# Kernel optimization log

Measured on AMD Instinct MI355X. Metric: run time of the kernel, lower is better.

Reference implementation:

```python
"""Hybrid bidirectional encoder trunk with Hymba-style parallel head groups.

Each of the DEPTH layers applies:
  one combined input projection of the (post-normalised) residual stream whose columns are
  partitioned into a bidirectional chunkwise mLSTM head group and a multi-head latent
  attention (MLA) head group -> per-group transforms -> concat -> one output projection
  -> DeepNorm post-LayerNorm -> gated MLP with a centred depthwise conv (ConvFFN)
  -> DeepNorm post-LayerNorm.
16 learned meta tokens are prepended to every sequence and dropped from the outputs.

Inputs : x_prompt (BATCH, SEQ, D_MODEL), x_sample (DEC_BATCH, DEC_SEQ, D_MODEL), weights.
Outputs: (y_prompt (BATCH, SEQ, D_MODEL), y_sample (DEC_BATCH, DEC_SEQ, D_MODEL)).
"""
import jax, jax.numpy as jnp
from jax import lax

D_MODEL = 2048
BATCH = 4
SEQ = 4096
DEPTH = 4
DEC_BATCH = 8
DEC_SEQ = 4096

N_META = 16
ML_HEADS = 4
ML_HEAD_DIM = 256
ML_WIDTH = ML_HEADS * ML_HEAD_DIM
ML_CHUNK = 64
META_PAD = ML_CHUNK - N_META
N_GATES = 4 * ML_HEADS
I_GATE_BIAS = 0.0
F_GATE_BIAS = 3.0
MLA_HEADS = 8
Q_LORA = 512
KV_LORA = 256
QK_NOPE = 128
QK_ROPE = 64
V_HEAD = 128
MLA_WIDTH = MLA_HEADS * V_HEAD
ROPE_THETA = 10000.0
ATTN_BLOCK = 128
MIX_WIDTH = ML_WIDTH + MLA_WIDTH
IN_COLS = 4 * ML_WIDTH + N_GATES + Q_LORA + KV_LORA + QK_ROPE
IN_SPLITS = (ML_WIDTH, 2 * ML_WIDTH, 3 * ML_WIDTH, 4 * ML_WIDTH,
             4 * ML_WIDTH + N_GATES,
             4 * ML_WIDTH + N_GATES + Q_LORA,
             4 * ML_WIDTH + N_GATES + Q_LORA + KV_LORA)
D_FF = 5632
CONV_W = 3
ALPHA = (2 * DEPTH) ** 0.25
BETA = (8 * DEPTH) ** -0.25
EPS = 1e-5
NEG = -1e30


def _layer_norm(x, g, b):
    xf = x.astype(jnp.float32)
    mu = jnp.mean(xf, axis=-1, keepdims=True)
    var = jnp.mean(jnp.square(xf - mu), axis=-1, keepdims=True)
    y = (xf - mu) * lax.rsqrt(var + EPS) * g.astype(jnp.float32) + b.astype(jnp.float32)
    return y.astype(x.dtype)


def _rms_norm(x, g):
    xf = x.astype(jnp.float32)
    y = xf * lax.rsqrt(jnp.mean(jnp.square(xf), axis=-1, keepdims=True) + EPS) * g.astype(jnp.float32)
    return y.astype(x.dtype)


def _rope_tables(seqlen):
    inv_freq = ROPE_THETA ** (-jnp.arange(0, QK_ROPE, 2, dtype=jnp.float32) / QK_ROPE)
    ang = jnp.arange(seqlen, dtype=jnp.float32)[:, None] * inv_freq[None, :]
    return jnp.cos(ang), jnp.sin(ang)


def _rope(x, cos, sin):
    half = QK_ROPE // 2
    xf = x.astype(jnp.float32)
    x1, x2 = xf[..., :half], xf[..., half:]
    return jnp.concatenate([x1 * cos - x2 * sin, x1 * sin + x2 * cos], axis=-1).astype(x.dtype)


def _mlstm_scan(q, k, v, log_i, log_f):
    bsz, nh, plen, dh = q.shape
    n_chunks = plen // ML_CHUNK

    def to_chunks(a):
        a = a.reshape(a.shape[:2] + (n_chunks, ML_CHUNK) + a.shape[3:])
        return jnp.moveaxis(a, 2, 0)

    lower = jnp.tril(jnp.ones((ML_CHUNK, ML_CHUNK), dtype=bool))

    def step(carry, inp):
        c_state, n_state, m_state = carry
        qc, kc, vc, lic, lfc = inp
        b = jnp.cumsum(lfc, axis=-1)
        d_mat = b[..., :, None] - b[..., None, :] + lic[..., None, :]
        d_mat = jnp.where(lower, d_mat, -jnp.inf)
        m_inter = b + m_state[..., None]
        m_t = jnp.maximum(m_inter, jnp.max(d_mat, axis=-1))
        w_inter = jnp.exp(m_inter - m_t)
        s = jnp.einsum('bhtd,bhsd->bhts', qc, kc) * jnp.exp(d_mat - m_t[..., None])
        num = (w_inter[..., None] * jnp.einsum('bhtd,bhde->bhte', qc, c_state)
               + jnp.einsum('bhts,bhse->bhte', s, vc))
        den = w_inter * jnp.einsum('bhtd,bhd->bht', qc, n_state) + jnp.sum(s, axis=-1)
        h = num / jnp.maximum(jnp.abs(den), jnp.exp(-m_t))[..., None]
        b_last = b[..., -1]
        g = b_last[..., None] - b + lic
        m_new = jnp.maximum(b_last + m_state, jnp.max(g, axis=-1))
        a = jnp.exp(b_last + m_state - m_new)
        w = jnp.exp(g - m_new[..., None])
        c_new = a[..., None, None] * c_state + jnp.einsum('bhs,bhsd,bhse->bhde', w, kc, vc)
        n_new = a[..., None] * n_state + jnp.einsum('bhs,bhsd->bhd', w, kc)
        return (c_new, n_new, m_new), h

    init = (jnp.zeros((bsz, nh, dh, dh), jnp.float32),
            jnp.zeros((bsz, nh, dh), jnp.float32),
            jnp.zeros((bsz, nh), jnp.float32))
    _, h = lax.scan(step, init, (to_chunks(q), to_chunks(k), to_chunks(v),
                                 to_chunks(log_i), to_chunks(log_f)))
    return jnp.moveaxis(h, 0, 2).reshape(bsz, nh, plen, dh)


def _mlstm_group(u_q, u_k, u_v, u_o, u_gate, b_gate, norm_g):
    bsz, seqlen, _ = u_q.shape
    f32 = jnp.float32

    def heads(a):
        return a.astype(f32).reshape(bsz, seqlen, ML_HEADS, ML_HEAD_DIM).transpose(0, 2, 1, 3)

    def pad(a, value=0.0):
        widths = ((0, 0), (0, 0), (META_PAD, 0)) + ((0, 0),) * (a.ndim - 3)
        return jnp.pad(a, widths, constant_values=value)

    def flip(a):
        return jnp.flip(a, axis=2)

    q = pad(heads(u_q))
    k = pad(heads(u_k) * ML_HEAD_DIM ** -0.5)
    v = pad(heads(u_v))
    gates = (u_gate.astype(f32) + b_gate.astype(f32)).transpose(0, 2, 1)
    i_fw, f_fw, i_bw, f_bw = jnp.split(gates, 4, axis=1)
    h_fw = _mlstm_scan(q, k, v, pad(i_fw, NEG), pad(jax.nn.log_sigmoid(f_fw)))
    h_bw = flip(_mlstm_scan(flip(q), flip(k), flip(v),
                            flip(pad(i_bw, NEG)), flip(pad(jax.nn.log_sigmoid(f_bw)))))
    h = (h_fw + h_bw)[:, :, META_PAD:]
    mu = jnp.mean(h, axis=-1, keepdims=True)
    var = jnp.mean(jnp.square(h - mu), axis=-1, keepdims=True)
    h = (h - mu) * lax.rsqrt(var + EPS) * norm_g.astype(f32).reshape(ML_HEADS, 1, ML_HEAD_DIM)
    h = h.transpose(0, 2, 1, 3).reshape(bsz, seqlen, ML_WIDTH)
    return (jax.nn.sigmoid(u_o.astype(f32)) * h).astype(u_o.dtype)


def _mla_group(u_dq, u_dkv, u_kr, q_norm_g, kv_norm_g, w_uq, w_ukv, cos, sin):
    bsz, seqlen, _ = u_dq.shape
    q = (_rms_norm(u_dq, q_norm_g) @ w_uq).reshape(bsz, seqlen, MLA_HEADS, QK_NOPE + QK_ROPE)
    q_nope = q[..., :QK_NOPE]
    q_rope = _rope(q[..., QK_NOPE:], cos[:, None, :], sin[:, None, :])
    kv = (_rms_norm(u_dkv, kv_norm_g) @ w_ukv).reshape(bsz, seqlen, MLA_HEADS, QK_NOPE + V_HEAD)
    k_nope, v = kv[..., :QK_NOPE], kv[..., QK_NOPE:]
    k_rope = _rope(u_kr, cos, sin)
    scale = (QK_NOPE + QK_ROPE) ** -0.5

    def attend(blk):
        qn, qr = blk
        s = (jnp.einsum('bthd,bshd->bhts', qn, k_nope)
             + jnp.einsum('bthd,bsd->bhts', qr, k_rope))
        p = jax.nn.softmax(s.astype(jnp.float32) * scale, axis=-1).astype(v.dtype)
        return jnp.einsum('bhts,bshd->bthd', p, v)

    o_meta = attend((q_nope[:, :N_META], q_rope[:, :N_META]))
    n_real = seqlen - N_META
    n_blocks = n_real // ATTN_BLOCK

    def to_blocks(a):
        a = a[:, N_META:].reshape((bsz, n_blocks, ATTN_BLOCK) + a.shape[2:])
        return jnp.moveaxis(a, 1, 0)

    o_real = lax.map(attend, (to_blocks(q_nope), to_blocks(q_rope)))
    o_real = jnp.moveaxis(o_real, 0, 1).reshape(bsz, n_real, MLA_HEADS, V_HEAD)
    return jnp.concatenate([o_meta, o_real], axis=1).reshape(bsz, seqlen, MLA_WIDTH)


def _dwconv(g, w, b):
    seqlen = g.shape[1]
    half = CONV_W // 2
    gp = jnp.pad(g, ((0, 0), (half, half), (0, 0)))
    out = gp[:, 0:seqlen] * w[0]
    for j in range(1, CONV_W):
        out = out + gp[:, j:j + seqlen] * w[j]
    return out + b


def _layer(h, cos, sin, w_in, b_gate, ml_norm_g, q_norm_g, kv_norm_g, w_uq, w_ukv, w_out,
           ln1_g, ln1_b, w_up, conv_w, conv_b, w_down, ln2_g, ln2_b):
    u = h @ w_in
    u_q, u_k, u_v, u_o, u_gate, u_dq, u_dkv, u_kr = jnp.split(u, IN_SPLITS, axis=-1)
    mix = jnp.concatenate([
        _mlstm_group(u_q, u_k, u_v, u_o, u_gate, b_gate, ml_norm_g),
        _mla_group(u_dq, u_dkv, u_kr, q_norm_g, kv_norm_g, w_uq, w_ukv, cos, sin),
    ], axis=-1) @ w_out
    h = _layer_norm(ALPHA * h + mix, ln1_g, ln1_b)
    gate, val = jnp.split(h @ w_up, 2, axis=-1)
    ffn = (jax.nn.silu(_dwconv(gate, conv_w, conv_b)) * val) @ w_down
    return _layer_norm(ALPHA * h + ffn, ln2_g, ln2_b)


def _trunk(x, meta_tokens, params):
    bsz = x.shape[0]
    meta = jnp.broadcast_to(meta_tokens.astype(x.dtype)[None], (bsz, N_META, D_MODEL))
    h = jnp.concatenate([meta, x], axis=1)
    cos, sin = _rope_tables(h.shape[1])
    for l in range(DEPTH):
        h = _layer(h, cos, sin, *[p[l] for p in params])
    return h[:, N_META:]


def setup_inputs(seed: int = 0) -> dict:
    key = jax.random.key(seed)
    ks = jax.random.split(key, 24)

    def nrm(k, shape, scale):
        return jax.random.normal(k, shape, jnp.float32) * scale

    gate_offset = jnp.repeat(jnp.array([I_GATE_BIAS, F_GATE_BIAS, I_GATE_BIAS, F_GATE_BIAS],
                                       jnp.float32), ML_HEADS)
    return {
        'x_prompt': nrm(ks[0], (BATCH, SEQ, D_MODEL), 1.0),
        'x_sample': nrm(ks[1], (DEC_BATCH, DEC_SEQ, D_MODEL), 1.0),
        'meta_tokens': nrm(ks[2], (N_META, D_MODEL), 1.0),
        'w_in': nrm(ks[3], (DEPTH, D_MODEL, IN_COLS), D_MODEL ** -0.5),
        'b_gates': gate_offset + nrm(ks[4], (DEPTH, N_GATES), 0.1),
        'ml_norm_g': 1.0 + nrm(ks[5], (DEPTH, ML_WIDTH), 0.02),
        'q_norm_g': 1.0 + nrm(ks[6], (DEPTH, Q_LORA), 0.02),
        'kv_norm_g': 1.0 + nrm(ks[7], (DEPTH, KV_LORA), 0.02),
        'w_uq': nrm(ks[8], (DEPTH, Q_LORA, MLA_HEADS * (QK_NOPE + QK_ROPE)), Q_LORA ** -0.5),
        'w_ukv': nrm(ks[9], (DEPTH, KV_LORA, MLA_HEADS * (QK_NOPE + V_HEAD)), KV_LORA ** -0.5),
        'w_out': nrm(ks[10], (DEPTH, MIX_WIDTH, D_MODEL), MIX_WIDTH ** -0.5 * BETA),
        'ln1_g': 1.0 + nrm(ks[11], (DEPTH, D_MODEL), 0.02),
        'ln1_b': nrm(ks[12], (DEPTH, D_MODEL), 0.02),
        'w_up': nrm(ks[13], (DEPTH, D_MODEL, 2 * D_FF), D_MODEL ** -0.5),
        'conv_w': nrm(ks[14], (DEPTH, CONV_W, D_FF), CONV_W ** -0.5),
        'conv_b': nrm(ks[15], (DEPTH, D_FF), 0.02),
        'w_down': nrm(ks[16], (DEPTH, D_FF, D_MODEL), D_FF ** -0.5 * BETA),
        'ln2_g': 1.0 + nrm(ks[17], (DEPTH, D_MODEL), 0.02),
        'ln2_b': nrm(ks[18], (DEPTH, D_MODEL), 0.02),
    }


def reference(x_prompt, x_sample, meta_tokens, w_in, b_gates, ml_norm_g, q_norm_g, kv_norm_g,
              w_uq, w_ukv, w_out, ln1_g, ln1_b, w_up, conv_w, conv_b, w_down, ln2_g, ln2_b):
    params = (w_in, b_gates, ml_norm_g, q_norm_g, kv_norm_g, w_uq, w_ukv, w_out,
              ln1_g, ln1_b, w_up, conv_w, conv_b, w_down, ln2_g, ln2_b)
    y_prompt = _trunk(x_prompt, meta_tokens, params)
    y_sample = _trunk(x_sample, meta_tokens, params)
    return (y_prompt, y_sample)
```

## Files before the change

### kernel.hip

```cpp
#include <hip/hip_runtime.h>
#include <cstdio>
#include <cstdint>

#define LAS __attribute__((address_space(3)))
#define GAS __attribute__((address_space(1)))
typedef float f32x2 __attribute__((ext_vector_type(2)));
typedef float f32x8 __attribute__((ext_vector_type(8)));
typedef float f32x16 __attribute__((ext_vector_type(16)));
typedef unsigned u32x2 __attribute__((ext_vector_type(2)));
typedef short s16x4 __attribute__((ext_vector_type(4)));
typedef __bf16 bf16x2v __attribute__((ext_vector_type(2)));

constexpr int DM = 2048, NSEQ = 12, LREAL = 4096, NMETA = 16, DEPTH = 4;
constexpr int NMAIN = NSEQ * LREAL;
constexpr int MROW0 = NMAIN;
constexpr int NTOK = NMAIN + NSEQ * NMETA;
constexpr int NPAN = 193, TP = NPAN * 256;
constexpr int PMETA = 192;
constexpr int INC = 4944, NIN = 5120;
constexpr int DFF = 5632, NUP = 2 * DFF;
constexpr int MLW = 1024, NQ = 1536, NKV = 2048;
constexpr float ALPHA = 1.681792830507429f;
constexpr float EPS = 1e-5f;
constexpr float NEGBIG = -1e30f;

constexpr size_t MiB = 1u << 20;
constexpr size_t WS_CTL = 0, CTL_BYTES = 1 * MiB;
constexpr size_t WS_COS = 1 * MiB;
constexpr size_t WS_SIN = WS_COS + (size_t)4112 * 32 * 4;
constexpr size_t WS_PAR = 2 * MiB + 128 * 1024;
constexpr int PO_BG = 0, PO_MLG = PO_BG + DEPTH * 16, PO_QG = PO_MLG + DEPTH * 1024, PO_KVG = PO_QG + DEPTH * 512, PO_L1G = PO_KVG + DEPTH * 256, PO_L1B = PO_L1G + DEPTH * 2048,
              PO_CW = PO_L1B + DEPTH * 2048, PO_CB = PO_CW + DEPTH * 3 * 5632, PO_L2G = PO_CB + DEPTH * 5632, PO_L2B = PO_L2G + DEPTH * 2048, PO_ONE = PO_L2B + DEPTH * 2048, PO_ZERO = PO_ONE + 2048, PO_END = PO_ZERO + 2048;
static_assert(WS_PAR + (size_t)PO_END * 4 <= 3 * MiB && WS_PAR >= 1 * MiB + 2 * 4112 * 32 * 4, "PAR block placement");
constexpr size_t WS_WIN = 3 * MiB;
constexpr size_t WS_WUQ = WS_WIN + (size_t)NIN * DM * 2;
constexpr size_t WS_WUKV = WS_WUQ + (size_t)NQ * 512 * 2;
constexpr size_t WS_WOUT = WS_WUKV + (size_t)NKV * 256 * 2;
constexpr size_t WS_WUP = WS_WOUT + (size_t)DM * DM * 2;
constexpr size_t WS_WDN = WS_WUP + (size_t)NUP * DM * 2;
constexpr size_t WS_STAT1 = WS_WDN + (size_t)DM * DFF * 2;
constexpr size_t WS_STAT2 = WS_CTL + 512 * 1024;
constexpr size_t WS_H = 100 * MiB;
constexpr size_t WS_PART = WS_H + 208 * MiB;
static_assert((size_t)NMAIN * DM * 2 <= 208 * MiB && 208 * MiB + (size_t)11 * 256 * DM * 4 <= (size_t)NMAIN * DM * 4, "PART sits between the bf16 rows and the f32 meta rows of H");
constexpr size_t WS_HB = WS_H + (size_t)TP * DM * 4;
constexpr size_t WS_R = WS_HB + (size_t)TP * DM * 2;
constexpr size_t WS_UQKVO = WS_R;
constexpr size_t WS_UDQ = WS_UQKVO + (size_t)TP * 4096 * 2;
constexpr size_t WS_UDKV = WS_UDQ + (size_t)TP * 512 * 2;
constexpr size_t WS_GATES = WS_UDKV + (size_t)TP * 256 * 2;
constexpr size_t WS_MKV = WS_GATES + (size_t)TP * 16 * 4;
constexpr size_t WS_KR = WS_MKV + (size_t)TP * NKV * 2;
constexpr size_t WS_RSTD = WS_KR + (size_t)TP * 64 * 2;
constexpr size_t WS_END_A = WS_RSTD + (size_t)TP * 2 * 4;
constexpr size_t WS_ACT = WS_R;
constexpr size_t WS_END_B = WS_ACT + (size_t)TP * DFF * 2;
constexpr size_t WS_NEED = (WS_END_A > WS_END_B ? WS_END_A : WS_END_B);
static_assert(WS_STAT1 + (size_t)TP * 8 <= WS_H && WS_STAT2 + (size_t)TP * 8 <= WS_CTL + CTL_BYTES, "weights and row statistics fit below H");
constexpr size_t DO_HSUM = 0;
constexpr size_t DO_MQ = DO_HSUM + (size_t)TP * MLW * 4;
constexpr size_t DO_GP = 340 * MiB;
constexpr size_t DO_SIDE = 0;
constexpr size_t DO_GVM = 32 * MiB;
static_assert(DO_MQ + (size_t)TP * NQ * 2 <= DO_GP && DO_GP + (size_t)96 * 65 * 200 * 4 <= (size_t)NMAIN * DM * 4 && (size_t)192 * 6 * DFF * 4 <= DO_GVM && DO_GVM + (size_t)256 * NUP * 2 <= (size_t)NMAIN * DM * 4, "d_out scratch fits");
constexpr int CW_BAR = 4096;

constexpr int RING_BYTES = 131072;
constexpr int MISC_OFF = RING_BYTES;
constexpr int LDS_BYTES = 147456;
constexpr int GRID = 256;

__device__ __forceinline__ int pos_of_row(int row) { return row < NMAIN ? NMETA + (row & (LREAL - 1)) : ((row - NMAIN) & (NMETA - 1)); }
__device__ __forceinline__ unsigned pk2(float lo, float hi) { f32x2 v = {lo, hi}; return __builtin_bit_cast(unsigned, __builtin_convertvector(v, bf16x2v)); }
__device__ __forceinline__ float bf_lo(unsigned w) { return __uint_as_float(w << 16); }
__device__ __forceinline__ float bf_hi(unsigned w) { return __uint_as_float(w & 0xffff0000u); }
typedef _Float16 f16x2v __attribute__((ext_vector_type(2)));
__device__ __forceinline__ unsigned pk2h(float lo, float hi) { f32x2 v = {lo, hi}; return __builtin_bit_cast(unsigned, __builtin_convertvector(v, f16x2v)); }
__device__ __forceinline__ float hf_lo(unsigned w) { return (float)__builtin_bit_cast(f16x2v, w)[0]; }
__device__ __forceinline__ float hf_hi(unsigned w) { return (float)__builtin_bit_cast(f16x2v, w)[1]; }
__device__ __forceinline__ float wave_sum(float v) {
#pragma unroll
    for (int o = 1; o < 64; o <<= 1) v += __shfl_xor(v, o);
    return v;
}
__device__ __forceinline__ float wave_max(float v) {
#pragma unroll
    for (int o = 1; o < 64; o <<= 1) v = fmaxf(v, __shfl_xor(v, o));
    return v;
}
namespace pg8 {
#define PG8_LAS __attribute__((address_space(3)))
typedef unsigned short bf16_t;
typedef short bf16x8 __attribute__((ext_vector_type(8)));
typedef float f32x4 __attribute__((ext_vector_type(4)));
typedef unsigned u32x4 __attribute__((ext_vector_type(4)));
constexpr int BM = 256, BK = 64, HALF = 128, HTB = HALF * BK * 2  , STAGE_BYTES = 8 * HTB, NXCD = 8, WGM = 4;

__host__ __device__ __forceinline__ int lds_byte(int r, int c) { const int st = (r >> 4) * 2 + (c >> 5), rr = r & 15, cc = c & 31, ob = rr * 64 + cc * 2; return st * 1024 + (ob ^ (((ob >> 9) & 1) << 5)); }
__host__ __device__ __forceinline__ void stage_rc(int b, int& R, int& C) { const int st = b / 1024, sb = b % 1024, swz = sb ^ (((sb >> 9) & 1) << 5); R = (st >> 1) * 16 + swz / 64; C = (st & 1) * 32 + (swz % 64) / 2; }
__host__ __device__ __forceinline__ int perm32(int rho) { const int n = rho >> 4, i = rho & 15; return 8 * (i >> 2) + 4 * n + (i & 3); }

struct Unit { int pm, pn, kk; };
struct Gemm { const bf16_t* A; const bf16_t* Bt; int M, N, K, ld; };

struct PanelOrder {
    int nM, nN, nwg, G, c, nMain, pm0, pmx;
    __device__ void init(int nMain_, int pm0_, int extra, int pmx_, int N, int G_, int c_) { nMain = nMain_; pm0 = pm0_; pmx = pmx_; nM = nMain_ + extra; nN = N / BM; nwg = nM * nN; G = G_; c = c_; }
    __device__ bool next(int i, Unit& u) const {
        const long L = (long)i * G + c; if (L >= nwg) return false;
        int wgid = (int)L; { const int q = nwg / NXCD, r = nwg % NXCD, xcd = wgid % NXCD, off = wgid / NXCD; wgid = (xcd < r ? xcd * (q + 1) : r * (q + 1) + (xcd - r) * q) + off; }
        const int nig = WGM * nN, gid = wgid / nig, fm = gid * WGM, gsz = (nM - fm) < WGM ? (nM - fm) : WGM;
        const int pl = fm + ((wgid % nig) % gsz); u.pm = pl < nMain ? pm0 + pl : pmx; u.pn = (wgid % nig) / gsz; u.kk = 0; return true;
    }
    __device__ __forceinline__ void a_ready(const Unit&) const {}
    __device__ __forceinline__ void done(const Unit&) const {}
};

struct SplitOrder {
    int pm, nN, nwg, G, c;
    __device__ void init(int pm_, int N, int nsplit, int G_, int c_) { pm = pm_; nN = N / BM; nwg = nN * nsplit; G = G_; c = c_; }
    __device__ bool next(int i, Unit& u) const { const int L = i * G + c; if (L >= nwg) return false; u.pm = pm; u.pn = L % nN; u.kk = L / nN; return true; }
    __device__ __forceinline__ void a_ready(const Unit&) const {}
    __device__ __forceinline__ void done(const Unit&) const {}
};

__device__ __forceinline__ u32x4 pack8(const f32x4 v0, const f32x4 v1) { u32x4 w; w.x = pk2(v0[0], v0[1]); w.y = pk2(v0[2], v0[3]); w.z = pk2(v1[0], v1[1]); w.w = pk2(v1[2], v1[3]); return w; }

struct EpiBf16G {
    static constexpr bool PERM = true, AFTER_DRAIN = false;
    bf16_t* O; int ldc; const float* rs; int pm_sub, pm_sp, pm_sp_out;
    __device__ __forceinline__ void operator()(const f32x4 (&acc)[2][2][4][2], const Unit& u, int wr, int wc, int fr, int fq) const {
        const int opm = (u.pm == pm_sp) ? pm_sp_out : u.pm - pm_sub;
        const int rin = u.pm * BM + wr * 64 + fr, rout = opm * BM + wr * 64 + fr, col0 = u.pn * BM + wc * 32 + 8 * fq;
#pragma unroll
        for (int ai = 0; ai < 2; ++ai)
#pragma unroll
            for (int m = 0; m < 4; ++m) { const float sc = rs ? rs[(size_t)(rin + ai * HALF + m * 16) * 2] : 1.f;
                bf16_t* rowp = O + (size_t)(rout + ai * HALF + m * 16) * ldc + col0;
#pragma unroll
                for (int bj = 0; bj < 2; ++bj) *(u32x4*)(rowp + bj * HALF) = pack8(acc[ai][bj][m][0] * sc, acc[ai][bj][m][1] * sc); }
    }
};
struct EpiWin {
    static constexpr bool PERM = true, AFTER_DRAIN = false;
    bf16_t *UQKVO, *UDQ, *UDKV, *KR; float* GATES; const float *COS, *SIN;
    __device__ __forceinline__ void operator()(const f32x4 (&acc)[2][2][4][2], const Unit& u, int wr, int wc, int fr, int fq) const {
        const int row0 = u.pm * BM + wr * 64 + fr;
        if (u.pn < 19) {
            bf16_t* base; int ldc, colt;
            if (u.pn < 16) { base = UQKVO; ldc = 4096; colt = u.pn * BM; } else if (u.pn < 18) { base = UDQ; ldc = 512; colt = (u.pn - 16) * BM; } else { base = UDKV; ldc = 256; colt = 0; }
            const int col0 = colt + wc * 32 + 8 * fq;
#pragma unroll
            for (int ai = 0; ai < 2; ++ai)
#pragma unroll
                for (int m = 0; m < 4; ++m) { bf16_t* rowp = base + (size_t)(row0 + ai * HALF + m * 16) * ldc + col0;
#pragma unroll
                    for (int bj = 0; bj < 2; ++bj) *(u32x4*)(rowp + bj * HALF) = pack8(acc[ai][bj][m][0], acc[ai][bj][m][1]); }
        } else {
            if (wc < 2) { const int g = 4 * wc + fq;
#pragma unroll
                for (int ai = 0; ai < 2; ++ai)
#pragma unroll
                    for (int m = 0; m < 4; ++m) { const int row = row0 + ai * HALF + m * 16, pos = pos_of_row(row);
                        const f32x4 cs = *(const f32x4*)(COS + pos * 32 + 4 * g), sn = *(const f32x4*)(SIN + pos * 32 + 4 * g);
                        const f32x4 x1 = acc[ai][0][m][0], x2 = acc[ai][0][m][1];
                        *(u32x4*)(KR + (size_t)row * 64 + 8 * g) = pack8(x1 * cs - x2 * sn, x1 * sn + x2 * cs); }
            } else if (wc == 2 && fq < 2) {
#pragma unroll
                for (int ai = 0; ai < 2; ++ai)
#pragma unroll
                    for (int m = 0; m < 4; ++m) { float* gp = GATES + (size_t)(row0 + ai * HALF + m * 16) * 16 + 8 * fq;
                        *(f32x4*)gp = acc[ai][0][m][0]; *(f32x4*)(gp + 4) = acc[ai][0][m][1]; }
            }
        }
    }
};
struct EpiQ {
    static constexpr bool PERM = true, AFTER_DRAIN = false;
    bf16_t* MQ; const float *RSTD, *COS, *SIN;
    __device__ __forceinline__ void operator()(const f32x4 (&acc)[2][2][4][2], const Unit& u, int wr, int wc, int fr, int fq) const {
        const int row0 = u.pm * BM + wr * 64 + fr, colb = u.pn * BM + wc * 32 + 8 * fq;
#pragma unroll
        for (int ai = 0; ai < 2; ++ai)
#pragma unroll
            for (int m = 0; m < 4; ++m) { const int row = row0 + ai * HALF + m * 16, pos = pos_of_row(row); const float sc = RSTD[(size_t)row * 2];
#pragma unroll
                for (int bj = 0; bj < 2; ++bj) { const int col0 = colb + bj * HALF, o = col0 % 192;
                    f32x4 v0 = acc[ai][bj][m][0] * sc, v1 = acc[ai][bj][m][1] * sc;
                    if (o >= 128) { const int g = (o - 128) >> 3; const f32x4 cs = *(const f32x4*)(COS + pos * 32 + 4 * g), sn = *(const f32x4*)(SIN + pos * 32 + 4 * g);
                        const f32x4 x1 = v0, x2 = v1; v0 = x1 * cs - x2 * sn; v1 = x1 * sn + x2 * cs; }
                    *(u32x4*)(MQ + (size_t)row * NQ + col0) = pack8(v0, v1); } }
    }
};
__device__ __forceinline__ void resid_ln_tile(float* __restrict__ Cw, const float* __restrict__ Cr, const float* __restrict__ st, const float* __restrict__ g, const float* __restrict__ b,
                                              int ldc, float alpha, const f32x4 (&acc)[2][2][4][2], int row0, int col0) {
    asm volatile("" ::: "memory");
#pragma unroll
    for (int ai = 0; ai < 2; ++ai)
#pragma unroll
        for (int bj = 0; bj < 2; ++bj) {
            f32x4 gv[2], bv[2], hv[4][2]; f32x2 ms[4];
#pragma unroll
            for (int n = 0; n < 2; ++n) { gv[n] = *(const f32x4*)(g + col0 + bj * HALF + n * 16) * alpha; bv[n] = *(const f32x4*)(b + col0 + bj * HALF + n * 16) * alpha; }
#pragma unroll
            for (int m = 0; m < 4; ++m) { const int row = row0 + ai * HALF + m * 16; ms[m] = *(const f32x2*)(st + (size_t)row * 2);
#pragma unroll
                for (int n = 0; n < 2; ++n) hv[m][n] = *(const f32x4*)(Cr + (size_t)row * ldc + col0 + bj * HALF + n * 16); }
#pragma unroll
            for (int m = 0; m < 4; ++m) { const int row = row0 + ai * HALF + m * 16;
#pragma unroll
                for (int n = 0; n < 2; ++n) *(f32x4*)(Cw + (size_t)row * ldc + col0 + bj * HALF + n * 16) = (hv[m][n] - ms[m][0]) * ms[m][1] * gv[n] + bv[n] + acc[ai][bj][m][n]; }
        }
}
__device__ __forceinline__ void resid_ln_tile_bf(bf16_t* __restrict__ Cw, const bf16_t* __restrict__ Cr, const float* __restrict__ st, const float* __restrict__ g, const float* __restrict__ b,
                                                 int ldc, float alpha, const f32x4 (&acc)[2][2][4][2], int row0, int col0) {
    asm volatile("" ::: "memory");
#pragma unroll
    for (int ai = 0; ai < 2; ++ai)
#pragma unroll
        for (int bj = 0; bj < 2; ++bj) {
            f32x4 gv[2], bv[2]; u32x4 hv[4]; f32x2 ms[4];
#pragma unroll
            for (int n = 0; n < 2; ++n) { gv[n] = *(const f32x4*)(g + col0 + bj * HALF + n * 4) * alpha; bv[n] = *(const f32x4*)(b + col0 + bj * HALF + n * 4) * alpha; }
#pragma unroll
            for (int m = 0; m < 4; ++m) { const int row = row0 + ai * HALF + m * 16; ms[m] = *(const f32x2*)(st + (size_t)row * 2);
                hv[m] = *(const u32x4*)(Cr + (size_t)row * ldc + col0 + bj * HALF); }
#pragma unroll
            for (int m = 0; m < 4; ++m) { const int row = row0 + ai * HALF + m * 16;
                const f32x4 h0 = {hf_lo(hv[m].x), hf_hi(hv[m].x), hf_lo(hv[m].y), hf_hi(hv[m].y)}, h1 = {hf_lo(hv[m].z), hf_hi(hv[m].z), hf_lo(hv[m].w), hf_hi(hv[m].w)};
                const f32x4 o0 = (h0 - ms[m][0]) * ms[m][1] * gv[0] + bv[0] + acc[ai][bj][m][0], o1 = (h1 - ms[m][0]) * ms[m][1] * gv[1] + bv[1] + acc[ai][bj][m][1];
                u32x4 w; w.x = pk2h(o0[0], o0[1]); w.y = pk2h(o0[2], o0[3]); w.z = pk2h(o1[0], o1[1]); w.w = pk2h(o1[2], o1[3]);
                *(u32x4*)(Cw + (size_t)row * ldc + col0 + bj * HALF) = w; }
        }
}
struct EpiResidLn {
    static constexpr bool PERM = true, AFTER_DRAIN = false;
    bf16_t* C; int ldc; float alpha; const float* st; const float* g; const float* b;
    __device__ __forceinline__ void operator()(const f32x4 (&acc)[2][2][4][2], const Unit& u, int wr, int wc, int fr, int fq) const {
        resid_ln_tile_bf(this->C, this->C, this->st, this->g, this->b, this->ldc, this->alpha, acc, u.pm * BM + wr * 64 + fr, u.pn * BM + wc * 32 + 8 * fq);
    }
};
struct EpiPart {
    static constexpr bool PERM = false, AFTER_DRAIN = false;
    float* P; int ldc;
    __device__ __forceinline__ void operator()(const f32x4 (&acc)[2][2][4][2], const Unit& u, int wr, int wc, int fr, int fq) const {
        const int row0 = u.kk * BM + wr * 64 + fr, col0 = u.pn * BM + wc * 32 + 4 * fq;
#pragma unroll
        for (int ai = 0; ai < 2; ++ai)
#pragma unroll
            for (int m = 0; m < 4; ++m) { float* rowp = P + (size_t)(row0 + ai * HALF + m * 16) * ldc + col0;
#pragma unroll
                for (int bj = 0; bj < 2; ++bj)
#pragma unroll
                    for (int n = 0; n < 2; ++n) *(f32x4*)(rowp + bj * HALF + n * 16) = acc[ai][bj][m][n]; }
    }
};

__device__ __forceinline__ float dpp_ror1(float x) { return __int_as_float(__builtin_amdgcn_mov_dpp(__float_as_int(x), 0x121, 0xf, 0xf, false)); }
__device__ __forceinline__ float dpp_ror15(float x) { return __int_as_float(__builtin_amdgcn_mov_dpp(__float_as_int(x), 0x12f, 0xf, 0xf, false)); }
struct EpiFfn {
    static constexpr bool PERM = true, AFTER_DRAIN = false;
    bf16_t* ACT; float* SIDE; bf16_t* GVM; const float *cw, *cb; PG8_LAS float* X;
    __device__ __forceinline__ void operator()(const f32x4 (&acc)[2][2][4][2], const Unit& u, int wr_in, int wc_in, int fr_in, int fq_in) const {
        int fr = fr_in, fq = fq_in, wr = wr_in, wc = wc_in; asm volatile("" : "+v"(fr), "+v"(fq), "+s"(wr), "+s"(wc));
        const int cj = wc * 32 + 8 * fq, c0 = u.pn * 128 + cj;
        if (u.pm == PMETA) {
#pragma unroll
            for (int ai = 0; ai < 2; ++ai)
#pragma unroll
                for (int m = 0; m < 4; ++m) { bf16_t* rowp = GVM + (size_t)(ai * HALF + wr * 64 + m * 16 + fr) * NUP + c0;
                    *(u32x4*)rowp = pack8(acc[ai][0][m][0], acc[ai][0][m][1]); *(u32x4*)(rowp + DFF) = pack8(acc[ai][1][m][0], acc[ai][1][m][1]); }
            return;
        }
        f32x4 w0[2], w1[2], w2[2], bb[2];
#pragma unroll
        for (int n = 0; n < 2; ++n) { w0[n] = *(const f32x4*)(cw + c0 + 4 * n); w1[n] = *(const f32x4*)(cw + DFF + c0 + 4 * n); w2[n] = *(const f32x4*)(cw + 2 * DFF + c0 + 4 * n); bb[n] = *(const f32x4*)(cb + c0 + 4 * n); }
#pragma unroll
        for (int ai = 0; ai < 2; ++ai) { const int b = 2 * ai + wr;
            if (fr == 0) { *(PG8_LAS f32x4*)(X + (b * 2 + 0) * 128 + cj) = acc[ai][0][0][0]; *(PG8_LAS f32x4*)(X + (b * 2 + 0) * 128 + cj + 4) = acc[ai][0][0][1]; }
            if (fr == 15) { *(PG8_LAS f32x4*)(X + (b * 2 + 1) * 128 + cj) = acc[ai][0][3][0]; *(PG8_LAS f32x4*)(X + (b * 2 + 1) * 128 + cj + 4) = acc[ai][0][3][1]; } }
        asm volatile("s_waitcnt lgkmcnt(0)" ::: "memory"); __builtin_amdgcn_s_barrier(); asm volatile("" ::: "memory");
        const bool is15 = fr == 15, is0 = fr == 0;
        const unsigned rowb = (unsigned)(u.pm * BM + wr * 64 + fr) * DFF + c0;
#pragma unroll
        for (int ai = 0; ai < 2; ++ai) { const int b = 2 * ai + wr;
            f32x4 xp[2], xn[2];
#pragma unroll
            for (int n = 0; n < 2; ++n) { xp[n] = b > 0 ? *(const PG8_LAS f32x4*)(X + ((b - 1) * 2 + 1) * 128 + cj + 4 * n) : (f32x4){0.f, 0.f, 0.f, 0.f};
                                          xn[n] = b < 3 ? *(const PG8_LAS f32x4*)(X + ((b + 1) * 2 + 0) * 128 + cj + 4 * n) : (f32x4){0.f, 0.f, 0.f, 0.f}; }
#pragma unroll
            for (int m = 0; m < 4; ++m) { u32x4 ow;
#pragma unroll
                for (int n = 0; n < 2; ++n) { f32x4 o;
#pragma unroll
                    for (int e = 0; e < 4; ++e) { const float g = acc[ai][0][m][n][e];
                        const float gup = m > 0 ? acc[ai][0][m > 0 ? m - 1 : 0][n][e] : xp[n][e], gdn = m < 3 ? acc[ai][0][m < 3 ? m + 1 : 3][n][e] : xn[n][e];
                        const float pv = dpp_ror1(is15 ? gup : g);
                        const float nx = dpp_ror15(is0 ? gdn : g);
                        const float x = w0[n][e] * pv + w1[n][e] * g + w2[n][e] * nx + bb[n][e];
                        o[e] = x * __builtin_amdgcn_rcpf(1.f + __expf(-x)) * acc[ai][1][m][n][e]; }
                    if (n == 0) { ow.x = pk2(o[0], o[1]); ow.y = pk2(o[2], o[3]); } else { ow.z = pk2(o[0], o[1]); ow.w = pk2(o[2], o[3]); } }
                bf16_t* dst = ACT + (rowb + (unsigned)(ai * HALF + m * 16) * DFF);
                if ((ai == 0 && m == 0) || (ai == 1 && m == 3)) {
                    const int r = ai * HALF + wr * 64 + m * 16 + fr;
                    if (r != 0 && r != 255) *(u32x4*)dst = ow;
                    const int slot = r == 0 ? 0 : r == 1 ? 1 : r == 254 ? 2 : r == 255 ? 3 : -1;
                    if (slot >= 0) { float* sp = SIDE + ((size_t)u.pm * 6 + slot) * DFF + c0; *(f32x4*)sp = acc[ai][0][m][0]; *(f32x4*)(sp + 4) = acc[ai][0][m][1];
                        if (slot == 0 || slot == 3) { float* vp = SIDE + ((size_t)u.pm * 6 + (slot == 0 ? 4 : 5)) * DFF + c0; *(f32x4*)vp = acc[ai][1][m][0]; *(f32x4*)(vp + 4) = acc[ai][1][m][1]; } }
                } else *(u32x4*)dst = ow;
            }
        }
    }
};
template <class Epi, class Sched, bool ALIGN_EPI = false, bool SP2 = false>
__device__ __forceinline__ void gemm_phase(PG8_LAS unsigned char* lds, const Gemm g, const Sched& S, const Epi& E) {
    int tid_ = threadIdx.x; asm volatile("" : "+v"(tid_));
    const int tid = tid_, wid = __builtin_amdgcn_readfirstlane(tid >> 6), lane = tid & 63, wr = wid >> 2, wc = wid & 3, fr = lane & 15, fq = lane >> 4;
    const int K = g.ld, nt = g.K / BK;
    unsigned voffA[2], voffB[2];
#pragma unroll
    for (int i = 0; i < 2; ++i) { int R, C; stage_rc(tid * 16 + i * 8192, R, C); const int Rb = Epi::PERM ? ((R & ~31) + perm32(R & 31)) : R;
        voffA[i] = (unsigned)(R * K + C) * 2u; voffB[i] = (unsigned)(Rb * K + C) * 2u; }
    const size_t kstep = (size_t)(BK * 2);
    const size_t hstep = (size_t)HALF * K * 2;
    const size_t tstep = 2 * hstep;
    const unsigned ldsw = (unsigned)wid * 1024u;
    const int aoff = lds_byte(wr * 64 + fr, fq * 8), boff = lds_byte(wc * 32 + fr, fq * 8);
#define PG8_SA(b, h) (((b) * 2 + (h)) * HTB)
#define PG8_SB(b, h) ((4 + (b) * 2 + (h)) * HTB)
#define PG8_STAGE(bufoff, gbase, voff) do { _Pragma("unroll") for (int _i = 0; _i < 2; ++_i) \
        __builtin_amdgcn_global_load_lds((const unsigned*)((const char*)(gbase) + (voff)[_i]), (PG8_LAS unsigned*)(lds + (bufoff) + ldsw + _i * 8192), 16, 0, 0); } while (0)
#define PG8_LDA(dst, b, h) do { _Pragma("unroll") for (int m = 0; m < 4; ++m) _Pragma("unroll") for (int k = 0; k < 2; ++k) dst[m][k] = *(const PG8_LAS bf16x8*)(lds + PG8_SA(b, h) + aoff + m * 2048 + k * 1024); } while (0)
#define PG8_LDB(dst, b, h) do { _Pragma("unroll") for (int n = 0; n < 2; ++n) _Pragma("unroll") for (int k = 0; k < 2; ++k) dst[n][k] = *(const PG8_LAS bf16x8*)(lds + PG8_SB(b, h) + boff + n * 2048 + k * 1024); } while (0)
#define PG8_MMA(ai, bj, At, Bt) do { __builtin_amdgcn_s_setprio(1); _Pragma("unroll") for (int m = 0; m < 4; ++m) _Pragma("unroll") for (int n = 0; n < 2; ++n) _Pragma("unroll") for (int k = 0; k < 2; ++k) \
        acc[ai][bj][m][n] = __builtin_amdgcn_mfma_f32_16x16x32_bf16(Bt[n][k], At[m][k], acc[ai][bj][m][n], 0, 0, 0); __builtin_amdgcn_s_setprio(0); } while (0)
#define PG8_WAIT_V(n) asm volatile("s_waitcnt vmcnt(" #n ")" ::: "memory")
#define PG8_WAIT_L(n) asm volatile("s_waitcnt lgkmcnt(" #n ")" ::: "memory")
#define PG8_BAR __builtin_amdgcn_s_barrier()
#define PG8_SCHED __builtin_amdgcn_sched_barrier(0)
    Unit cur, nxt; int ui = 0;
    if (!S.next(0, cur)) return;
    f32x4 acc[2][2][4][2];
#pragma unroll
    for (int a = 0; a < 2; ++a)
#pragma unroll
        for (int b = 0; b < 2; ++b)
#pragma unroll
            for (int m = 0; m < 4; ++m)
#pragma unroll
                for (int n = 0; n < 2; ++n) acc[a][b][m][n] = (f32x4){0.f, 0.f, 0.f, 0.f};
    bf16x8 At[4][2], B0[2][2], B1[2][2];
    const size_t sstep = (size_t)g.K * 2;
    const char* cA = (const char*)g.A + (size_t)cur.pm * tstep + (size_t)cur.kk * sstep; const char* cB = (const char*)g.Bt + (size_t)cur.pn * tstep + (size_t)cur.kk * sstep;
    S.a_ready(cur);
    if constexpr (SP2) {
        PG8_STAGE(PG8_SB(0, 0), cB, voffB); PG8_STAGE(PG8_SB(0, 1), cB + hstep, voffB); PG8_STAGE(PG8_SA(0, 0), cA, voffA); PG8_STAGE(PG8_SA(0, 1), cA + hstep, voffA);
        if (wr == 1) PG8_BAR;
        PG8_WAIT_V(2); PG8_BAR;
        PG8_STAGE(PG8_SB(1, 0), cB + kstep, voffB); PG8_STAGE(PG8_SA(1, 0), cA + kstep, voffA); PG8_STAGE(PG8_SB(1, 1), cB + hstep + kstep, voffB);
        PG8_WAIT_V(6); PG8_BAR;
    } else {
        PG8_STAGE(PG8_SB(0, 0), cB, voffB); PG8_STAGE(PG8_SA(0, 0), cA, voffA); PG8_STAGE(PG8_SB(0, 1), cB + hstep, voffB); PG8_STAGE(PG8_SA(0, 1), cA + hstep, voffA);
        if (wr == 1) PG8_BAR;
        PG8_WAIT_V(4); PG8_BAR;
        PG8_STAGE(PG8_SB(1, 0), cB + kstep, voffB); PG8_STAGE(PG8_SA(1, 0), cA + kstep, voffA); PG8_STAGE(PG8_SB(1, 1), cB + hstep + kstep, voffB);
        PG8_WAIT_V(6); PG8_BAR;
    }
    for (;;) {
        const bool has_next = S.next(ui + 1, nxt);
        const char* nA = has_next ? (const char*)g.A + (size_t)nxt.pm * tstep + (size_t)nxt.kk * sstep : cA; const char* nB = has_next ? (const char*)g.Bt + (size_t)nxt.pn * tstep + (size_t)nxt.kk * sstep : cB;
        for (int t = 0; t < nt; t += 2) {
            const bool last = (t == nt - 2);
            const char* a1 = cA + (size_t)(t + 1) * kstep;
            const char* a2 = last ? nA : cA + (size_t)(t + 2) * kstep; const char* b2 = last ? nB : cB + (size_t)(t + 2) * kstep;
            const char* a3 = a2 + kstep; const char* b3 = b2 + kstep;
            if (last && has_next) S.a_ready(nxt);
            if constexpr (SP2) {
            PG8_LDB(B0, 0, 0); PG8_LDB(B1, 0, 1); PG8_SCHED; PG8_LDA(At, 0, 0); PG8_STAGE(PG8_SA(1, 1), a1 + hstep, voffA);
            PG8_WAIT_V(8); PG8_WAIT_L(0); PG8_BAR; PG8_MMA(0, 0, At, B0); PG8_MMA(0, 1, At, B1); PG8_BAR; PG8_SCHED;
            PG8_LDA(At, 0, 1); PG8_STAGE(PG8_SB(0, 0), b2, voffB); PG8_STAGE(PG8_SB(0, 1), b2 + hstep, voffB); PG8_STAGE(PG8_SA(0, 0), a2, voffA);
            PG8_WAIT_V(8); PG8_WAIT_L(0); PG8_BAR; PG8_MMA(1, 0, At, B0); PG8_MMA(1, 1, At, B1); PG8_BAR; PG8_SCHED;
            PG8_LDB(B0, 1, 0); PG8_LDB(B1, 1, 1); PG8_SCHED; PG8_LDA(At, 1, 0); PG8_STAGE(PG8_SA(0, 1), a2 + hstep, voffA);
            PG8_WAIT_V(8); PG8_WAIT_L(0); PG8_BAR; PG8_MMA(0, 0, At, B0); PG8_MMA(0, 1, At, B1); PG8_BAR; PG8_SCHED;
            PG8_LDA(At, 1, 1); PG8_STAGE(PG8_SB(1, 0), b3, voffB); PG8_STAGE(PG8_SB(1, 1), b3 + hstep, voffB); PG8_STAGE(PG8_SA(1, 0), a3, voffA);
            PG8_WAIT_V(8); PG8_WAIT_L(0); PG8_BAR; PG8_MMA(1, 0, At, B0); PG8_MMA(1, 1, At, B1); PG8_BAR; PG8_SCHED;
            } else {
            PG8_LDB(B0, 0, 0); PG8_SCHED; PG8_LDA(At, 0, 0); PG8_STAGE(PG8_SA(1, 1), a1 + hstep, voffA);
            PG8_WAIT_L(8); PG8_BAR; PG8_WAIT_L(0); PG8_MMA(0, 0, At, B0); PG8_BAR; PG8_SCHED;
            PG8_LDB(B1, 0, 1); PG8_STAGE(PG8_SB(0, 0), b2, voffB);
            PG8_BAR; PG8_WAIT_L(0); PG8_MMA(0, 1, At, B1); PG8_BAR;
            PG8_LDA(At, 0, 1); PG8_STAGE(PG8_SA(0, 0), a2, voffA);
            PG8_BAR; PG8_WAIT_L(0); PG8_MMA(1, 0, At, B0); PG8_BAR; PG8_SCHED;
            PG8_STAGE(PG8_SB(0, 1), b2 + hstep, voffB);
            PG8_WAIT_V(6); PG8_BAR; PG8_MMA(1, 1, At, B1); PG8_BAR;
            PG8_LDB(B0, 1, 0); PG8_SCHED; PG8_LDA(At, 1, 0); PG8_STAGE(PG8_SA(0, 1), a2 + hstep, voffA);
            PG8_WAIT_L(8); PG8_BAR; PG8_WAIT_L(0); PG8_MMA(0, 0, At, B0); PG8_BAR; PG8_SCHED;
            PG8_LDB(B1, 1, 1); PG8_STAGE(PG8_SB(1, 0), b3, voffB);
            PG8_BAR; PG8_WAIT_L(0); PG8_MMA(0, 1, At, B1); PG8_BAR;
            PG8_LDA(At, 1, 1); PG8_STAGE(PG8_SA(1, 0), a3, voffA);
            PG8_BAR; PG8_WAIT_L(0); PG8_MMA(1, 0, At, B0); PG8_BAR; PG8_SCHED;
            PG8_STAGE(PG8_SB(1, 1), b3 + hstep, voffB);
            PG8_WAIT_V(6); PG8_BAR; PG8_MMA(1, 1, At, B1); PG8_BAR;
            }
        }
        if constexpr (ALIGN_EPI) { if (wr == 0) PG8_BAR; }
        if constexpr (!Epi::AFTER_DRAIN) { E(acc, cur, wr, wc, fr, fq); S.done(cur); }
        if (!has_next) break;
#pragma unroll
        for (int a = 0; a < 2; ++a)
#pragma unroll
            for (int b = 0; b < 2; ++b)
#pragma unroll
                for (int m = 0; m < 4; ++m)
#pragma unroll
                    for (int n = 0; n < 2; ++n) acc[a][b][m][n] = (f32x4){0.f, 0.f, 0.f, 0.f};
        cur = nxt; cA = nA; cB = nB; ++ui;
        if constexpr (ALIGN_EPI) { if (wr == 1) PG8_BAR; }
    }
    PG8_WAIT_V(0);
    if constexpr (!ALIGN_EPI) { if (wr == 0) PG8_BAR; }
    PG8_BAR;
    if constexpr (Epi::AFTER_DRAIN) { E.fused(acc, cur, wr, wc, fr, fq, lds, wid, lane); S.done(cur); }
#undef PG8_SA
#undef PG8_SB
#undef PG8_STAGE
#undef PG8_LDA
#undef PG8_LDB
#undef PG8_MMA
#undef PG8_WAIT_V
#undef PG8_WAIT_L
#undef PG8_BAR
#undef PG8_SCHED
}
}
#define XB_TMO      128
#define XB_XCNT(j)  (256  + 64 * (j))
#define XB_XSUB(j)  (1280 + 64 * (j))
#define XB_XGEN(j)  (2304 + 64 * (j))
#define XB_TOP      3328
#define XB_TOPGEN   3392
#define XCD_BAR_WORDS 3456
#define XB_SPIN_CAP (1u << 21)

__device__ __forceinline__ unsigned xb_ld(unsigned* p)              { return __hip_atomic_load(p, __ATOMIC_RELAXED, __HIP_MEMORY_SCOPE_AGENT); }
__device__ __forceinline__ unsigned xb_add(unsigned* p, unsigned v) { return __hip_atomic_fetch_add(p, v, __ATOMIC_RELAXED, __HIP_MEMORY_SCOPE_AGENT); }
__device__ __forceinline__ unsigned xb_xcc_id() { return (unsigned)__builtin_amdgcn_s_getreg((3 << 11) | 20) & 0xFu; }
#define XB_SPIN(cond, bar) do { unsigned _sp = 0; while (cond) { __builtin_amdgcn_s_sleep(1); \
    if ((++_sp & 255u) == 0u) { if (xb_ld(&(bar)[XB_TMO])) break; if (_sp > XB_SPIN_CAP) { atomicAdd(&(bar)[XB_TMO], 1u); break; } } } } while (0)

struct XcdBarrier {
    unsigned* bar; unsigned x;
    volatile LAS unsigned* st;
};

__device__ __forceinline__ XcdBarrier xcd_barrier_post(unsigned* bar, volatile LAS unsigned* st) {
    XcdBarrier b; b.bar = bar; b.x = (unsigned)__builtin_amdgcn_readfirstlane((int)xb_xcc_id()); b.st = st;
    if (threadIdx.x == 0) (void)xb_add(&bar[XB_XCNT(b.x)], 1u);
    return b;
}
__device__ __forceinline__ void xcd_barrier_complete(unsigned* bar, unsigned x, unsigned& nloc, unsigned& nx) {
    const unsigned G = gridDim.x * gridDim.y * gridDim.z;
    unsigned sum, cnt, mine, sp = 0u;
    for (;;) {
        sum = 0u; cnt = 0u; mine = 0u;
#pragma unroll
        for (unsigned j = 0; j < 16; ++j) { const unsigned c = xb_ld(&bar[XB_XCNT(j)]); sum += c; cnt += (c > 0u) ? 1u : 0u; }
        mine = xb_ld(&bar[XB_XCNT(x)]);
        if (sum == G) { mine = xb_ld(&bar[XB_XCNT(x)]); break; }
        __builtin_amdgcn_s_sleep(1);
        if ((++sp & 255u) == 0u) { if (xb_ld(&bar[XB_TMO])) break; if (sp > XB_SPIN_CAP) { atomicAdd(&bar[XB_TMO], 1u); break; } }
    }
    nloc = mine > 0u ? mine : 1u; nx = cnt > 0u ? cnt : 1u;
}

__device__ __forceinline__ void xcd_barrier(const XcdBarrier& b) {
// ... 800 lines not shown
```

Before: 25.89 ms.

## Permute FFN A-row staging so conv neighbours sit in adjacent lanes

Adds a PERMA row permutation to the A-operand staging of the up-projection GEMM. Each lane's four m-fragments then hold four consecutive sequence rows (row = 4*fr + m) instead of rows strided by 16. The depthwise conv epilogue can read most neighbours from registers and needs only one DPP shift per boundary fragment, replacing per-element rotate-and-select, and the math is vectorised over f32x4. Output row indexing and side-buffer slot handling are remapped to match, which adds index complexity and risks mis-mapping the edge rows.

```diff
diff --git a/kernel.hip b/kernel.hip
--- a/kernel.hip
+++ b/kernel.hip
@@ -127,7 +127,7 @@
 __device__ __forceinline__ u32x4 pack8(const f32x4 v0, const f32x4 v1) { u32x4 w; w.x = pk2(v0[0], v0[1]); w.y = pk2(v0[2], v0[3]); w.z = pk2(v1[0], v1[1]); w.w = pk2(v1[2], v1[3]); return w; }
 
 struct EpiBf16G {
-    static constexpr bool PERM = true, AFTER_DRAIN = false;
+    static constexpr bool PERM = true, AFTER_DRAIN = false, PERMA = false;
     bf16_t* O; int ldc; const float* rs; int pm_sub, pm_sp, pm_sp_out;
     __device__ __forceinline__ void operator()(const f32x4 (&acc)[2][2][4][2], const Unit& u, int wr, int wc, int fr, int fq) const {
         const int opm = (u.pm == pm_sp) ? pm_sp_out : u.pm - pm_sub;
@@ -142,7 +142,7 @@
     }
 };
 struct EpiWin {
-    static constexpr bool PERM = true, AFTER_DRAIN = false;
+    static constexpr bool PERM = true, AFTER_DRAIN = false, PERMA = false;
     bf16_t *UQKVO, *UDQ, *UDKV, *KR; float* GATES; const float *COS, *SIN;
     __device__ __forceinline__ void operator()(const f32x4 (&acc)[2][2][4][2], const Unit& u, int wr, int wc, int fr, int fq) const {
         const int row0 = u.pm * BM + wr * 64 + fr;
@@ -176,7 +176,7 @@
     }
 };
 struct EpiQ {
-    static constexpr bool PERM = true, AFTER_DRAIN = false;
+    static constexpr bool PERM = true, AFTER_DRAIN = false, PERMA = false;
     bf16_t* MQ; const float *RSTD, *COS, *SIN;
     __device__ __forceinline__ void operator()(const f32x4 (&acc)[2][2][4][2], const Unit& u, int wr, int wc, int fr, int fq) const {
         const int row0 = u.pm * BM + wr * 64 + fr, colb = u.pn * BM + wc * 32 + 8 * fq;
@@ -234,14 +234,14 @@
         }
 }
 struct EpiResidLn {
-    static constexpr bool PERM = true, AFTER_DRAIN = false;
+    static constexpr bool PERM = true, AFTER_DRAIN = false, PERMA = false;
     bf16_t* C; int ldc; float alpha; const float* st; const float* g; const float* b;
     __device__ __forceinline__ void operator()(const f32x4 (&acc)[2][2][4][2], const Unit& u, int wr, int wc, int fr, int fq) const {
         resid_ln_tile_bf(this->C, this->C, this->st, this->g, this->b, this->ldc, this->alpha, acc, u.pm * BM + wr * 64 + fr, u.pn * BM + wc * 32 + 8 * fq);
     }
 };
 struct EpiPart {
-    static constexpr bool PERM = false, AFTER_DRAIN = false;
+    static constexpr bool PERM = false, AFTER_DRAIN = false, PERMA = false;
     float* P; int ldc;
     __device__ __forceinline__ void operator()(const f32x4 (&acc)[2][2][4][2], const Unit& u, int wr, int wc, int fr, int fq) const {
         const int row0 = u.kk * BM + wr * 64 + fr, col0 = u.pn * BM + wc * 32 + 4 * fq;
@@ -256,10 +256,10 @@
     }
 };
 
-__device__ __forceinline__ float dpp_ror1(float x) { return __int_as_float(__builtin_amdgcn_mov_dpp(__float_as_int(x), 0x121, 0xf, 0xf, false)); }
-__device__ __forceinline__ float dpp_ror15(float x) { return __int_as_float(__builtin_amdgcn_mov_dpp(__float_as_int(x), 0x12f, 0xf, 0xf, false)); }
+__device__ __forceinline__ float dpp_shr1_old(float old, float x) { return __int_as_float(__builtin_amdgcn_update_dpp(__float_as_int(old), __float_as_int(x), 0x111, 0xf, 0xf, false)); }
+__device__ __forceinline__ float dpp_shl1_old(float old, float x) { return __int_as_float(__builtin_amdgcn_update_dpp(__float_as_int(old), __float_as_int(x), 0x101, 0xf, 0xf, false)); }
 struct EpiFfn {
-    static constexpr bool PERM = true, AFTER_DRAIN = false;
+    static constexpr bool PERM = true, AFTER_DRAIN = false, PERMA = true;
     bf16_t* ACT; float* SIDE; bf16_t* GVM; const float *cw, *cb; PG8_LAS float* X;
     __device__ __forceinline__ void operator()(const f32x4 (&acc)[2][2][4][2], const Unit& u, int wr_in, int wc_in, int fr_in, int fq_in) const {
         int fr = fr_in, fq = fq_in, wr = wr_in, wc = wc_in; asm volatile("" : "+v"(fr), "+v"(fq), "+s"(wr), "+s"(wc));
@@ -268,7 +268,7 @@
 #pragma unroll
             for (int ai = 0; ai < 2; ++ai)
 #pragma unroll
-                for (int m = 0; m < 4; ++m) { bf16_t* rowp = GVM + (size_t)(ai * HALF + wr * 64 + m * 16 + fr) * NUP + c0;
+                for (int m = 0; m < 4; ++m) { bf16_t* rowp = GVM + (size_t)(ai * HALF + wr * 64 + 4 * fr + m) * NUP + c0;
                     *(u32x4*)rowp = pack8(acc[ai][0][m][0], acc[ai][0][m][1]); *(u32x4*)(rowp + DFF) = pack8(acc[ai][1][m][0], acc[ai][1][m][1]); }
             return;
         }
@@ -280,29 +280,30 @@
             if (fr == 0) { *(PG8_LAS f32x4*)(X + (b * 2 + 0) * 128 + cj) = acc[ai][0][0][0]; *(PG8_LAS f32x4*)(X + (b * 2 + 0) * 128 + cj + 4) = acc[ai][0][0][1]; }
             if (fr == 15) { *(PG8_LAS f32x4*)(X + (b * 2 + 1) * 128 + cj) = acc[ai][0][3][0]; *(PG8_LAS f32x4*)(X + (b * 2 + 1) * 128 + cj + 4) = acc[ai][0][3][1]; } }
         asm volatile("s_waitcnt lgkmcnt(0)" ::: "memory"); __builtin_amdgcn_s_barrier(); asm volatile("" ::: "memory");
-        const bool is15 = fr == 15, is0 = fr == 0;
-        const unsigned rowb = (unsigned)(u.pm * BM + wr * 64 + fr) * DFF + c0;
+        const unsigned rowb = (unsigned)(u.pm * BM + wr * 64 + 4 * fr) * DFF + c0;
 #pragma unroll
         for (int ai = 0; ai < 2; ++ai) { const int b = 2 * ai + wr;
             f32x4 xp[2], xn[2];
 #pragma unroll
             for (int n = 0; n < 2; ++n) { xp[n] = b > 0 ? *(const PG8_LAS f32x4*)(X + ((b - 1) * 2 + 1) * 128 + cj + 4 * n) : (f32x4){0.f, 0.f, 0.f, 0.f};
                                           xn[n] = b < 3 ? *(const PG8_LAS f32x4*)(X + ((b + 1) * 2 + 0) * 128 + cj + 4 * n) : (f32x4){0.f, 0.f, 0.f, 0.f}; }
+            f32x4 up0[2], dn3[2];
+#pragma unroll
+            for (int n = 0; n < 2; ++n)
+#pragma unroll
+                for (int e = 0; e < 4; ++e) { up0[n][e] = dpp_shr1_old(xp[n][e], acc[ai][0][3][n][e]); dn3[n][e] = dpp_shl1_old(xn[n][e], acc[ai][0][0][n][e]); }
 #pragma unroll
             for (int m = 0; m < 4; ++m) { u32x4 ow;
 #pragma unroll
-                for (int n = 0; n < 2; ++n) { f32x4 o;
-#pragma unroll
-                    for (int e = 0; e < 4; ++e) { const float g = acc[ai][0][m][n][e];
-                        const float gup = m > 0 ? acc[ai][0][m > 0 ? m - 1 : 0][n][e] : xp[n][e], gdn = m < 3 ? acc[ai][0][m < 3 ? m + 1 : 3][n][e] : xn[n][e];
-                        const float pv = dpp_ror1(is15 ? gup : g);
-                        const float nx = dpp_ror15(is0 ? gdn : g);
-                        const float x = w0[n][e] * pv + w1[n][e] * g + w2[n][e] * nx + bb[n][e];
-                        o[e] = x * __builtin_amdgcn_rcpf(1.f + __expf(-x)) * acc[ai][1][m][n][e]; }
+                for (int n = 0; n < 2; ++n) {
+                    const f32x4 g = acc[ai][0][m][n], pv = m > 0 ? acc[ai][0][m > 0 ? m - 1 : 0][n] : up0[n], nx = m < 3 ? acc[ai][0][m < 3 ? m + 1 : 3][n] : dn3[n];
+                    const f32x4 x = w0[n] * pv + w1[n] * g + w2[n] * nx + bb[n]; f32x4 o;
+#pragma unroll
+                    for (int e = 0; e < 4; ++e) o[e] = x[e] * __builtin_amdgcn_rcpf(1.f + __expf(-x[e])) * acc[ai][1][m][n][e];
                     if (n == 0) { ow.x = pk2(o[0], o[1]); ow.y = pk2(o[2], o[3]); } else { ow.z = pk2(o[0], o[1]); ow.w = pk2(o[2], o[3]); } }
-                bf16_t* dst = ACT + (rowb + (unsigned)(ai * HALF + m * 16) * DFF);
-                if ((ai == 0 && m == 0) || (ai == 1 && m == 3)) {
-                    const int r = ai * HALF + wr * 64 + m * 16 + fr;
+                bf16_t* dst = ACT + (rowb + (unsigned)(ai * HALF + m) * DFF);
+                if (ai == 0 ? m < 2 : m >= 2) {
+                    const int r = ai * HALF + wr * 64 + 4 * fr + m;
                     if (r != 0 && r != 255) *(u32x4*)dst = ow;
                     const int slot = r == 0 ? 0 : r == 1 ? 1 : r == 254 ? 2 : r == 255 ? 3 : -1;
                     if (slot >= 0) { float* sp = SIDE + ((size_t)u.pm * 6 + slot) * DFF + c0; *(f32x4*)sp = acc[ai][0][m][0]; *(f32x4*)(sp + 4) = acc[ai][0][m][1];
@@ -320,7 +321,8 @@
     unsigned voffA[2], voffB[2];
 #pragma unroll
     for (int i = 0; i < 2; ++i) { int R, C; stage_rc(tid * 16 + i * 8192, R, C); const int Rb = Epi::PERM ? ((R & ~31) + perm32(R & 31)) : R;
-        voffA[i] = (unsigned)(R * K + C) * 2u; voffB[i] = (unsigned)(Rb * K + C) * 2u; }
+        const int Ra = Epi::PERMA ? ((R & ~63) | ((R & 15) << 2) | ((R >> 4) & 3)) : R;
+        voffA[i] = (unsigned)(Ra * K + C) * 2u; voffB[i] = (unsigned)(Rb * K + C) * 2u; }
     const size_t kstep = (size_t)(BK * 2);
     const size_t hstep = (size_t)HALF * K * 2;
     const size_t tstep = 2 * hstep;
```

New measurement: 25.84 ms. About the same (-0.2%).
